# Kernel tuning notes

Hardware: AMD Instinct MI355X
Metric: run time of the kernel (lower is better)

The kernel has to match this reference:

```python
"""Hybrid bidirectional encoder block: parallel token mixers (LongNet-style dilated sliding-window attention + differential attention) on one shared RMS-normalised input, merged by per-channel sigmoid gates (Griffin-style), followed by a squared-ReLU MLP and a final RMSNorm.

Inputs: x (BATCH, SEQ, D_MODEL) float32 plus per-layer weights stacked on a leading DEPTH axis.
Output: (BATCH, SEQ, D_MODEL).
"""
import math
import jax, jax.numpy as jnp
from jax import lax
import numpy as np

D_MODEL = 1024
BATCH = 16
SEQ = 4096
DEPTH = 1

HEAD_DIM = 64
HALF_DIM = HEAD_DIM // 2
A_HEADS = 8
A_WIDTH = A_HEADS * HEAD_DIM
DILATED_PATTERNS = ((128, 1), (512, 4), (2048, 16))
B_HEADS = 4
B_QK_WIDTH = B_HEADS * 2 * HEAD_DIM
B_V_WIDTH = B_HEADS * 2 * HEAD_DIM
IN_WIDTHS = (A_WIDTH, A_WIDTH, A_WIDTH, B_QK_WIDTH, B_QK_WIDTH, B_V_WIDTH, D_MODEL, D_MODEL)
IN_WIDTH = 3 * A_WIDTH + 2 * B_QK_WIDTH + B_V_WIDTH + 2 * D_MODEL
D_FF = 4 * D_MODEL
ROPE_THETA = 10000.0
NORM_EPS = 1e-6
SUBLN_EPS = 1e-5
Q_BLOCK = 128


def lambda_init_fn(layer):
    return 0.8 - 0.6 * math.exp(-0.3 * layer)


def rms_norm(x, g, eps):
    xf = x.astype(jnp.float32)
    y = xf * lax.rsqrt(jnp.mean(xf * xf, axis=-1, keepdims=True) + eps)
    return (y * g.astype(jnp.float32)).astype(x.dtype)


def rope_tables(seq, dtype):
    pos = jnp.arange(seq, dtype=jnp.float32)
    inv_freq = ROPE_THETA ** (-jnp.arange(0, HEAD_DIM, 2, dtype=jnp.float32) / HEAD_DIM)
    ang = pos[:, None] * inv_freq[None, :]
    ang = jnp.concatenate([ang, ang], axis=-1)
    return jnp.cos(ang).astype(dtype), jnp.sin(ang).astype(dtype)


def apply_rope(t, cos, sin):
    shp = t.shape
    t4 = t.reshape(shp[0], shp[1], -1, HEAD_DIM)
    rot = jnp.concatenate([-t4[..., HALF_DIM:], t4[..., :HALF_DIM]], axis=-1)
    out = t4 * cos[None, :, None, :] + rot * sin[None, :, None, :]
    return out.reshape(shp)


def banded_window_attention(q, k, v, half):
    """Centred sliding-window attention |i-j| <= half over (N, L, H, Dh) sequences.
    Queries in blocks of `half`, each block sees its own and both neighbouring key blocks.
    Returns output (N, L, H, Dh) and log-sum-exp (N, L, H) in float32."""
    n, L, h, dh = q.shape
    blk = half
    nb = -(-L // blk)
    lp = nb * blk
    qb = jnp.pad(q, ((0, 0), (0, lp - L), (0, 0), (0, 0))).reshape(n, nb, blk, h, dh)
    pad_kv = ((0, 0), (blk, lp - L + blk), (0, 0), (0, 0))
    kp = jnp.pad(k, pad_kv).reshape(n, nb + 2, blk, h, dh)
    vp = jnp.pad(v, pad_kv).reshape(n, nb + 2, blk, h, dh)
    kw = jnp.concatenate([kp[:, :-2], kp[:, 1:-1], kp[:, 2:]], axis=2)
    vw = jnp.concatenate([vp[:, :-2], vp[:, 1:-1], vp[:, 2:]], axis=2)
    qpos = jnp.arange(nb)[:, None] * blk + jnp.arange(blk)[None, :]
    kpos = (jnp.arange(nb)[:, None] - 1) * blk + jnp.arange(3 * blk)[None, :]
    rel = kpos[:, None, :] - qpos[:, :, None]
    valid = (jnp.abs(rel) <= half) & (kpos[:, None, :] >= 0) & (kpos[:, None, :] < L)
    scale = 1.0 / math.sqrt(dh)
    s = jnp.einsum('ncqhd,nckhd->nhcqk', qb, kw).astype(jnp.float32) * scale
    s = jnp.where(valid[None, None], s, -jnp.inf)
    lse = jax.nn.logsumexp(s, axis=-1)
    p = jnp.exp(s - lse[..., None])
    o = jnp.einsum('nhcqk,nckhd->ncqhd', p.astype(v.dtype), vw).reshape(n, lp, h, dh)[:, :L]
    lse = lse.transpose(0, 2, 3, 1).reshape(n, lp, h)[:, :L]
    return o, lse


def dilated_window_attention(q, k, v):
    """LongNet-style mixture of dilations, bidirectional. For each (window, dilation) pair the
    keys at offsets m*dilation, |m| <= window/(2*dilation), are gathered by stride (phase split
    of the sequence), attended, and the three partial outputs are combined weighted by their
    softmax denominators. q,k,v: (B, S, H, Dh)."""
    b, s, h, dh = q.shape
    outs, lses = [], []
    for window, dil in DILATED_PATTERNS:
        half = window // (2 * dil)
        ls = s // dil

        def to_phase(t):
            return t.reshape(b, ls, dil, h, dh).transpose(0, 2, 1, 3, 4).reshape(b * dil, ls, h, dh)

        o, lse = banded_window_attention(to_phase(q), to_phase(k), to_phase(v), half)
        outs.append(o.reshape(b, dil, ls, h, dh).transpose(0, 2, 1, 3, 4).reshape(b, s, h, dh))
        lses.append(lse.reshape(b, dil, ls, h).transpose(0, 2, 1, 3).reshape(b, s, h))
    w = jax.nn.softmax(jnp.stack(lses, axis=0), axis=0)
    return jnp.einsum('pbsh,pbshd->bshd', w.astype(q.dtype), jnp.stack(outs, axis=0))


def differential_attention(q, k, v, lam, lam_init, subln_g):
    """Bidirectional differential attention. q,k: (B, S, H, 2, Dh), v: (B, S, H, 2Dh).
    out = (softmax(q1 k1^T) - lam * softmax(q2 k2^T)) v, per-head RMSNorm, times (1 - lam_init).
    Queries swept in blocks of Q_BLOCK against all keys."""
    b, s, h, _, dh = q.shape
    nq = s // Q_BLOCK
    scale = 1.0 / math.sqrt(dh)
    qblocks = q.reshape(b, nq, Q_BLOCK, h, 2, dh).transpose(1, 0, 2, 3, 4, 5)

    def block(qb):
        sc = jnp.einsum('bqhcd,bkhcd->bhcqk', qb, k).astype(jnp.float32) * scale
        p = jax.nn.softmax(sc, axis=-1)
        pd = p[:, :, 0] - lam * p[:, :, 1]
        return jnp.einsum('bhqk,bkhe->bqhe', pd.astype(v.dtype), v)

    o = lax.map(block, qblocks)
    o = o.transpose(1, 0, 2, 3, 4).reshape(b, s, h, 2 * dh)
    return rms_norm(o, subln_g, SUBLN_EPS) * (1.0 - lam_init)


def setup_inputs(seed: int = 0) -> dict:
    key = jax.random.key(seed)
    ks = jax.random.split(key, 16)
    f32 = jnp.float32

    def nrm(k, shape, scale):
        return jax.random.normal(k, shape, f32) * scale

    return {
        "x": nrm(ks[0], (BATCH, SEQ, D_MODEL), 1.0),
        "w_in": nrm(ks[1], (DEPTH, D_MODEL, IN_WIDTH), D_MODEL ** -0.5),
        "w_branch_a": nrm(ks[2], (DEPTH, A_WIDTH, D_MODEL), A_WIDTH ** -0.5),
        "w_branch_b": nrm(ks[3], (DEPTH, B_V_WIDTH, D_MODEL), B_V_WIDTH ** -0.5),
        "w_out": nrm(ks[4], (DEPTH, D_MODEL, D_MODEL), D_MODEL ** -0.5),
        "lambda_q1": nrm(ks[5], (DEPTH, HEAD_DIM), 0.1),
        "lambda_k1": nrm(ks[6], (DEPTH, HEAD_DIM), 0.1),
        "lambda_q2": nrm(ks[7], (DEPTH, HEAD_DIM), 0.1),
        "lambda_k2": nrm(ks[8], (DEPTH, HEAD_DIM), 0.1),
        "diff_subln_g": 1.0 + nrm(ks[9], (DEPTH, 2 * HEAD_DIM), 0.02),
        "norm_mix_g": 1.0 + nrm(ks[10], (DEPTH, D_MODEL), 0.02),
        "norm_mlp_g": 1.0 + nrm(ks[11], (DEPTH, D_MODEL), 0.02),
        "w_ff1": nrm(ks[12], (DEPTH, D_MODEL, D_FF), D_MODEL ** -0.5),
        "w_ff2": nrm(ks[13], (DEPTH, D_FF, D_MODEL), D_FF ** -0.5),
        "norm_final_g": 1.0 + nrm(ks[14], (D_MODEL,), 0.02),
    }


def reference(x, w_in, w_branch_a, w_branch_b, w_out, lambda_q1, lambda_k1, lambda_q2, lambda_k2,
              diff_subln_g, norm_mix_g, norm_mlp_g, w_ff1, w_ff2, norm_final_g):
    b, s, _ = x.shape
    cos, sin = rope_tables(s, x.dtype)
    split_idx = np.cumsum(IN_WIDTHS)[:-1].tolist()
    for l in range(DEPTH):
        h_in = rms_norm(x, norm_mix_g[l], NORM_EPS)
        proj = h_in @ w_in[l]
        qa, ka, va, qb, kb, vb, ga, gb = jnp.split(proj, split_idx, axis=-1)
        qa = apply_rope(qa.reshape(b, s, A_HEADS, HEAD_DIM), cos, sin)
        ka = apply_rope(ka.reshape(b, s, A_HEADS, HEAD_DIM), cos, sin)
        va = va.reshape(b, s, A_HEADS, HEAD_DIM)
        qb = apply_rope(qb.reshape(b, s, B_HEADS, 2, HEAD_DIM), cos, sin)
        kb = apply_rope(kb.reshape(b, s, B_HEADS, 2, HEAD_DIM), cos, sin)
        vb = vb.reshape(b, s, B_HEADS, 2 * HEAD_DIM)

        ya = dilated_window_attention(qa, ka, va).reshape(b, s, A_WIDTH) @ w_branch_a[l]

        lam_init = lambda_init_fn(l)
        lam = (jnp.exp(jnp.sum(lambda_q1[l].astype(jnp.float32) * lambda_k1[l].astype(jnp.float32)))
               - jnp.exp(jnp.sum(lambda_q2[l].astype(jnp.float32) * lambda_k2[l].astype(jnp.float32)))
               + lam_init)
        yb = differential_attention(qb, kb, vb, lam, lam_init, diff_subln_g[l]).reshape(b, s, B_V_WIDTH) @ w_branch_b[l]

        merged = jax.nn.sigmoid(ga) * ya + jax.nn.sigmoid(gb) * yb
        x = x + merged @ w_out[l]

        h2 = rms_norm(x, norm_mlp_g[l], NORM_EPS)
        x = x + jnp.square(jax.nn.relu(h2 @ w_ff1[l])) @ w_ff2[l]
    return rms_norm(x, norm_final_g, NORM_EPS)
```

## Files before the change

kernel.hip:

```cpp
#include <hip/hip_runtime.h>
#include <hip/hip_cooperative_groups.h>
#include <cstdio>
#include <cstdint>
namespace cg = cooperative_groups;
namespace pg8 {
#define PG8_LAS __attribute__((address_space(3)))
typedef unsigned short bf16_t;
typedef short bf16x8 __attribute__((ext_vector_type(8)));
typedef float f32x4 __attribute__((ext_vector_type(4)));
typedef unsigned u32x4 __attribute__((ext_vector_type(4)));
constexpr int BM = 256, BK = 64, HALF = 128, HTB = HALF * BK * 2  , STAGE_BYTES = 8 * HTB, NXCD = 8, WGM = 8;

__host__ __device__ __forceinline__ int lds_byte(int r, int c) { const int st = (r >> 4) * 2 + (c >> 5), rr = r & 15, cc = c & 31, ob = rr * 64 + cc * 2; return st * 1024 + (ob ^ (((ob >> 9) & 1) << 5)); }
__host__ __device__ __forceinline__ void stage_rc(int b, int& R, int& C) { const int st = b / 1024, sb = b % 1024, swz = sb ^ (((sb >> 9) & 1) << 5); R = (st >> 1) * 16 + swz / 64; C = (st & 1) * 32 + (swz % 64) / 2; }
__host__ __device__ __forceinline__ int perm32(int rho) { const int n = rho >> 4, i = rho & 15; return 8 * (i >> 2) + 4 * n + (i & 3); }

struct Unit { int pm, pn; };
struct Gemm { const bf16_t* A; const bf16_t* Bt; int M, N, K; };

struct StaticOrder {
    int nM, nN, nwg, G, c;
    __host__ __device__ void init(int M, int N, int G_, int c_) { nM = M / BM; nN = N / BM; nwg = nM * nN; G = G_; c = c_; }
    __host__ __device__ bool next(int i, Unit& u) const {
        const long L = (long)i * G + c; if (L >= nwg) return false;
        int wgid = (int)L; { const int q = nwg / NXCD, r = nwg % NXCD, xcd = wgid % NXCD, off = wgid / NXCD; wgid = (xcd < r ? xcd * (q + 1) : r * (q + 1) + (xcd - r) * q) + off; }
        const int nig = WGM * nN, gid = wgid / nig, fm = gid * WGM, gsz = (nM - fm) < WGM ? (nM - fm) : WGM;
        u.pm = fm + ((wgid % nig) % gsz); u.pn = (wgid % nig) / gsz; return true;
    }
    __device__ __forceinline__ void a_ready(const Unit&) const {}
    __device__ __forceinline__ void done(const Unit&) const {}
};

__device__ __forceinline__ unsigned cvt_pk_bf16(float lo, float hi) { unsigned r; asm volatile("v_cvt_pk_bf16_f32 %0, %1, %2" : "=v"(r) : "v"(lo), "v"(hi)); return r; }
template <class Epi, class Sched, bool ALIGN_EPI = false, bool SP2 = false>
__device__ __forceinline__ void gemm_phase(PG8_LAS unsigned char* lds, const Gemm g, const Sched& S, const Epi& E) {
    const int tid = threadIdx.x, wid = __builtin_amdgcn_readfirstlane(tid >> 6), lane = tid & 63, wr = wid >> 2, wc = wid & 3, fr = lane & 15, fq = lane >> 4;
    const int K = g.K, nt = K / BK;
    unsigned voffA[2], voffB[2];
#pragma unroll
    for (int i = 0; i < 2; ++i) { int R, C; stage_rc(tid * 16 + i * 8192, R, C); const int Rb = Epi::PERM ? ((R & ~31) + perm32(R & 31)) : R;
        voffA[i] = (unsigned)(R * K + C) * 2u; voffB[i] = (unsigned)(Rb * K + C) * 2u; }
    const size_t kstep = (size_t)(BK * 2);
    const size_t hstep = (size_t)HALF * K * 2;
    const size_t tstep = 2 * hstep;
    const unsigned ldsw = (unsigned)wid * 1024u;
    const int aoff = lds_byte(wr * 64 + fr, fq * 8), boff = lds_byte(wc * 32 + fr, fq * 8);
#define PG8_SA(b, h) (((b) * 2 + (h)) * HTB)
#define PG8_SB(b, h) ((4 + (b) * 2 + (h)) * HTB)
#define PG8_STAGE(bufoff, gbase, voff) do { _Pragma("unroll") for (int _i = 0; _i < 2; ++_i) \
        __builtin_amdgcn_global_load_lds((const unsigned*)((const char*)(gbase) + (voff)[_i]), (PG8_LAS unsigned*)(lds + (bufoff) + ldsw + _i * 8192), 16, 0, 0); } while (0)
#define PG8_LDA(dst, b, h) do { _Pragma("unroll") for (int m = 0; m < 4; ++m) _Pragma("unroll") for (int k = 0; k < 2; ++k) dst[m][k] = *(const PG8_LAS bf16x8*)(lds + PG8_SA(b, h) + aoff + m * 2048 + k * 1024); } while (0)
#define PG8_LDB(dst, b, h) do { _Pragma("unroll") for (int n = 0; n < 2; ++n) _Pragma("unroll") for (int k = 0; k < 2; ++k) dst[n][k] = *(const PG8_LAS bf16x8*)(lds + PG8_SB(b, h) + boff + n * 2048 + k * 1024); } while (0)
#define PG8_MMA(ai, bj, At, Bt) do { __builtin_amdgcn_s_setprio(1); _Pragma("unroll") for (int m = 0; m < 4; ++m) _Pragma("unroll") for (int n = 0; n < 2; ++n) _Pragma("unroll") for (int k = 0; k < 2; ++k) \
        acc[ai][bj][m][n] = __builtin_amdgcn_mfma_f32_16x16x32_bf16(Bt[n][k], At[m][k], acc[ai][bj][m][n], 0, 0, 0); __builtin_amdgcn_s_setprio(0); } while (0)
#define PG8_WAIT_V(n) asm volatile("s_waitcnt vmcnt(" #n ")" ::: "memory")
#define PG8_WAIT_L(n) asm volatile("s_waitcnt lgkmcnt(" #n ")" ::: "memory")
#define PG8_BAR __builtin_amdgcn_s_barrier()
#define PG8_SCHED __builtin_amdgcn_sched_barrier(0)
    Unit cur, nxt; int ui = 0;
    if (!S.next(0, cur)) return;
    f32x4 acc[2][2][4][2];
#pragma unroll
    for (int a = 0; a < 2; ++a)
#pragma unroll
        for (int b = 0; b < 2; ++b)
#pragma unroll
            for (int m = 0; m < 4; ++m)
#pragma unroll
                for (int n = 0; n < 2; ++n) acc[a][b][m][n] = (f32x4){0.f, 0.f, 0.f, 0.f};
    bf16x8 At[4][2], B0[2][2], B1[2][2];
    const char* cA = (const char*)g.A + (size_t)cur.pm * tstep; const char* cB = (const char*)g.Bt + (size_t)cur.pn * tstep;
    S.a_ready(cur);
    if constexpr (SP2) {
        PG8_STAGE(PG8_SB(0, 0), cB, voffB); PG8_STAGE(PG8_SB(0, 1), cB + hstep, voffB); PG8_STAGE(PG8_SA(0, 0), cA, voffA); PG8_STAGE(PG8_SA(0, 1), cA + hstep, voffA);
        if (wr == 1) PG8_BAR;
        PG8_WAIT_V(2); PG8_BAR;
        PG8_STAGE(PG8_SB(1, 0), cB + kstep, voffB); PG8_STAGE(PG8_SA(1, 0), cA + kstep, voffA); PG8_STAGE(PG8_SB(1, 1), cB + hstep + kstep, voffB);
        PG8_WAIT_V(6); PG8_BAR;
    } else {
        PG8_STAGE(PG8_SB(0, 0), cB, voffB); PG8_STAGE(PG8_SA(0, 0), cA, voffA); PG8_STAGE(PG8_SB(0, 1), cB + hstep, voffB); PG8_STAGE(PG8_SA(0, 1), cA + hstep, voffA);
        if (wr == 1) PG8_BAR;
        PG8_WAIT_V(4); PG8_BAR;
        PG8_STAGE(PG8_SB(1, 0), cB + kstep, voffB); PG8_STAGE(PG8_SA(1, 0), cA + kstep, voffA); PG8_STAGE(PG8_SB(1, 1), cB + hstep + kstep, voffB);
        PG8_WAIT_V(6); PG8_BAR;
    }
    for (;;) {
        const bool has_next = S.next(ui + 1, nxt);
        const char* nA = has_next ? (const char*)g.A + (size_t)nxt.pm * tstep : cA; const char* nB = has_next ? (const char*)g.Bt + (size_t)nxt.pn * tstep : cB;
        int t_first = 0;
        if constexpr (SP2 && Epi::RELAX) { if (ui > 0) {
            size_t ks_ = kstep; asm volatile("" : "+s"(ks_));
            PG8_LDB(B0, 0, 0); PG8_LDB(B1, 0, 1); PG8_SCHED; PG8_LDA(At, 0, 0); PG8_STAGE(PG8_SA(1, 1), cA + ks_ + hstep, voffA);
            PG8_WAIT_V(24); PG8_WAIT_L(0); PG8_BAR; PG8_MMA(0, 0, At, B0); PG8_MMA(0, 1, At, B1); PG8_BAR; PG8_SCHED;
            PG8_LDA(At, 0, 1); PG8_STAGE(PG8_SB(0, 0), cB + 2 * ks_, voffB); PG8_STAGE(PG8_SB(0, 1), cB + 2 * ks_ + hstep, voffB); PG8_STAGE(PG8_SA(0, 0), cA + 2 * ks_, voffA);
            PG8_WAIT_V(24); PG8_WAIT_L(0); PG8_BAR; PG8_MMA(1, 0, At, B0); PG8_MMA(1, 1, At, B1); PG8_BAR; PG8_SCHED;
            PG8_LDB(B0, 1, 0); PG8_LDB(B1, 1, 1); PG8_SCHED; PG8_LDA(At, 1, 0); PG8_STAGE(PG8_SA(0, 1), cA + 2 * ks_ + hstep, voffA);
            PG8_WAIT_V(8); PG8_WAIT_L(0); PG8_BAR; PG8_MMA(0, 0, At, B0); PG8_MMA(0, 1, At, B1); PG8_BAR; PG8_SCHED;
            PG8_LDA(At, 1, 1); PG8_STAGE(PG8_SB(1, 0), cB + 3 * ks_, voffB); PG8_STAGE(PG8_SB(1, 1), cB + 3 * ks_ + hstep, voffB); PG8_STAGE(PG8_SA(1, 0), cA + 3 * ks_, voffA);
            PG8_WAIT_V(8); PG8_WAIT_L(0); PG8_BAR; PG8_MMA(1, 0, At, B0); PG8_MMA(1, 1, At, B1); PG8_BAR; PG8_SCHED;
            t_first = 2; } }
        for (int t = t_first; t < nt; t += 2) {
            if constexpr (Epi::MIDK) { if (t == (nt >> 1)) E.mid(acc, cur, wr, wc, fr, fq); }
            const bool last = (t == nt - 2);
            const char* a1 = cA + (size_t)(t + 1) * kstep;
            const char* a2 = last ? nA : cA + (size_t)(t + 2) * kstep; const char* b2 = last ? nB : cB + (size_t)(t + 2) * kstep;
            const char* a3 = a2 + kstep; const char* b3 = b2 + kstep;
            if (last && has_next) S.a_ready(nxt);
            if constexpr (SP2) {
            PG8_LDB(B0, 0, 0); PG8_LDB(B1, 0, 1); PG8_SCHED; PG8_LDA(At, 0, 0); PG8_STAGE(PG8_SA(1, 1), a1 + hstep, voffA);
            PG8_WAIT_V(8); PG8_WAIT_L(0); PG8_BAR; PG8_MMA(0, 0, At, B0); PG8_MMA(0, 1, At, B1); PG8_BAR; PG8_SCHED;
            PG8_LDA(At, 0, 1); PG8_STAGE(PG8_SB(0, 0), b2, voffB); PG8_STAGE(PG8_SB(0, 1), b2 + hstep, voffB); PG8_STAGE(PG8_SA(0, 0), a2, voffA);
            PG8_WAIT_V(8); PG8_WAIT_L(0); PG8_BAR; PG8_MMA(1, 0, At, B0); PG8_MMA(1, 1, At, B1); PG8_BAR; PG8_SCHED;
            PG8_LDB(B0, 1, 0); PG8_LDB(B1, 1, 1); PG8_SCHED; PG8_LDA(At, 1, 0); PG8_STAGE(PG8_SA(0, 1), a2 + hstep, voffA);
            PG8_WAIT_V(8); PG8_WAIT_L(0); PG8_BAR; PG8_MMA(0, 0, At, B0); PG8_MMA(0, 1, At, B1); PG8_BAR; PG8_SCHED;
            PG8_LDA(At, 1, 1); PG8_STAGE(PG8_SB(1, 0), b3, voffB); PG8_STAGE(PG8_SB(1, 1), b3 + hstep, voffB); PG8_STAGE(PG8_SA(1, 0), a3, voffA);
            PG8_WAIT_V(8); PG8_WAIT_L(0); PG8_BAR; PG8_MMA(1, 0, At, B0); PG8_MMA(1, 1, At, B1); PG8_BAR; PG8_SCHED;
            } else {
            PG8_LDB(B0, 0, 0); PG8_SCHED; PG8_LDA(At, 0, 0); PG8_STAGE(PG8_SA(1, 1), a1 + hstep, voffA);
            PG8_WAIT_L(8); PG8_BAR; PG8_WAIT_L(0); PG8_MMA(0, 0, At, B0); PG8_BAR; PG8_SCHED;
            PG8_LDB(B1, 0, 1); PG8_STAGE(PG8_SB(0, 0), b2, voffB);
            PG8_BAR; PG8_WAIT_L(0); PG8_MMA(0, 1, At, B1); PG8_BAR;
            PG8_LDA(At, 0, 1); PG8_STAGE(PG8_SA(0, 0), a2, voffA);
            PG8_BAR; PG8_WAIT_L(0); PG8_MMA(1, 0, At, B0); PG8_BAR; PG8_SCHED;
            PG8_STAGE(PG8_SB(0, 1), b2 + hstep, voffB);
            PG8_WAIT_V(6); PG8_BAR; PG8_MMA(1, 1, At, B1); PG8_BAR;
            PG8_LDB(B0, 1, 0); PG8_SCHED; PG8_LDA(At, 1, 0); PG8_STAGE(PG8_SA(0, 1), a2 + hstep, voffA);
            PG8_WAIT_L(8); PG8_BAR; PG8_WAIT_L(0); PG8_MMA(0, 0, At, B0); PG8_BAR; PG8_SCHED;
            PG8_LDB(B1, 1, 1); PG8_STAGE(PG8_SB(1, 0), b3, voffB);
            PG8_BAR; PG8_WAIT_L(0); PG8_MMA(0, 1, At, B1); PG8_BAR;
            PG8_LDA(At, 1, 1); PG8_STAGE(PG8_SA(1, 0), a3, voffA);
            PG8_BAR; PG8_WAIT_L(0); PG8_MMA(1, 0, At, B0); PG8_BAR; PG8_SCHED;
            PG8_STAGE(PG8_SB(1, 1), b3 + hstep, voffB);
            PG8_WAIT_V(6); PG8_BAR; PG8_MMA(1, 1, At, B1); PG8_BAR;
            }
// ... 112 lines not shown
    }
    for (int idx = (vcu * 512 + tid); idx < SEQ * 32; idx += G * 512) {
        const int pos = idx >> 5, i = idx & 31;
        const float inv = powf(10000.0f, -(float)(2 * i) / 64.0f);
        const float ang = (float)pos * inv;
        const double a = (double)ang;
        const double kq = rint(a * 0.63661977236758134308);
        const double r = fma(-kq, 1.57079632679489661923, a);
        const double r2 = r * r;
        double sp = 1.0 / 6227020800.0; sp = sp * r2 - 1.0 / 39916800.0; sp = sp * r2 + 1.0 / 362880.0; sp = sp * r2 - 1.0 / 5040.0; sp = sp * r2 + 1.0 / 120.0; sp = sp * r2 - 1.0 / 6.0; sp = sp * r2 + 1.0; sp *= r;
        double cp = 1.0 / 479001600.0; cp = cp * r2 - 1.0 / 3628800.0; cp = cp * r2 + 1.0 / 40320.0; cp = cp * r2 - 1.0 / 720.0; cp = cp * r2 + 1.0 / 24.0; cp = cp * r2 - 0.5; cp = cp * r2 + 1.0;
        const int q = ((int)kq) & 3;
        const double sv = (q == 0) ? sp : (q == 1) ? cp : (q == 2) ? -sp : -cp;
        const double cv = (q == 0) ? cp : (q == 1) ? -sp : (q == 2) ? -cp : sp;
        ((f32x2*)(ws + WS_ROPE))[idx] = (f32x2){(float)cv, (float)sv};
    }
    bf16* XN = (bf16*)(ws + WS_XN);
    f32x4 gv[4];
#pragma unroll
    for (int j = 0; j < 4; ++j) gv[j] = ((const f32x4*)A.g_mix)[lane + 64 * j];
    for (int m = gw; m < M; m += NGW) {
        const f32x4* xr = (const f32x4*)(A.x + (size_t)m * DM) + lane;
        f32x4 v[4]; float s = 0.f;
#pragma unroll
        for (int j = 0; j < 4; ++j) { v[j] = xr[64 * j]; s += (v[j].x * v[j].x + v[j].y * v[j].y) + (v[j].z * v[j].z + v[j].w * v[j].w); }
        const float rstd = 1.0f / sqrtf(wave_sum(s) * (1.0f / DM) + 1e-6f);
        u32x2* o8 = (u32x2*)(XN + (size_t)m * DM) + lane;
#pragma unroll
        for (int j = 0; j < 4; ++j) { u32x2 w; w.x = pk2(v[j].x * rstd * gv[j].x, v[j].y * rstd * gv[j].y); w.y = pk2(v[j].z * rstd * gv[j].z, v[j].w * rstd * gv[j].w); o8[64 * j] = w; }
    }
}

struct EpiIn {
    static constexpr bool PERM = true, AFTER_DRAIN = false, MIDK = false, RELAX = true;
    unsigned char* ws;
    __device__ __forceinline__ void operator()(const f32x4 (&acc)[2][2][4][2], const pg8::Unit& u, int wr, int wc, int fr, int fq) const {
        const int pn = u.pn, row0 = u.pm * 256 + wr * 64 + fr;
        if (pn >= 12) {
            unsigned char* dst = (unsigned char*)(ws + (pn >= 16 ? WS_SGB : WS_SGA)); const int colt = ((pn - 12) & 3) * 256 + wc * 32 + 8 * fq;
#pragma unroll
            for (int ai = 0; ai < 2; ++ai)
#pragma unroll
                for (int m = 0; m < 4; ++m) { unsigned char* rp = dst + (size_t)(row0 + ai * 128 + m * 16) * 1024 + colt;
#pragma unroll
                    for (int bj = 0; bj < 2; ++bj) { float sg[8];
#pragma unroll
                        for (int j = 0; j < 8; ++j) sg[j] = fmaxf(255.0f * __builtin_amdgcn_rcpf(1.0f + __builtin_amdgcn_exp2f(-1.4426950408889634f * acc[ai][bj][m][j >> 2][j & 3])), 1.0f);
                        u32x2 w; w.x = 0u; w.y = 0u;
                        w.x = __builtin_amdgcn_cvt_pk_u8_f32(sg[0], 0, w.x); w.x = __builtin_amdgcn_cvt_pk_u8_f32(sg[1], 1, w.x); w.x = __builtin_amdgcn_cvt_pk_u8_f32(sg[2], 2, w.x); w.x = __builtin_amdgcn_cvt_pk_u8_f32(sg[3], 3, w.x);
                        w.y = __builtin_amdgcn_cvt_pk_u8_f32(sg[4], 0, w.y); w.y = __builtin_amdgcn_cvt_pk_u8_f32(sg[5], 1, w.y); w.y = __builtin_amdgcn_cvt_pk_u8_f32(sg[6], 2, w.y); w.y = __builtin_amdgcn_cvt_pk_u8_f32(sg[7], 3, w.y);
                        *(u32x2*)(rp + bj * 128) = w; } }
        } else {
            const int reg = pn >> 1;
            bf16* dst = (bf16*)(ws + WS_QA + (size_t)reg * 64 * MiB);
            if (reg == 2 || reg == 5) {
                const int colt = (pn & 1) * 256 + wc * 32 + 8 * fq;
#pragma unroll
                for (int ai = 0; ai < 2; ++ai)
#pragma unroll
                    for (int m = 0; m < 4; ++m) { bf16* rp = dst + (size_t)(row0 + ai * 128 + m * 16) * 512 + colt;
#pragma unroll
                        for (int bj = 0; bj < 2; ++bj) { const f32x4 v0 = acc[ai][bj][m][0], v1 = acc[ai][bj][m][1];
                            u32x4 w; w.x = pk2(v0[0], v0[1]); w.y = pk2(v0[2], v0[3]); w.z = pk2(v1[0], v1[1]); w.w = pk2(v1[2], v1[3]); *(u32x4*)(rp + bj * 128) = w; } }
            } else {
                const float sc = (reg == 0 || reg == 3) ? QSCALE : 1.0f;
                const f32x4* rope = (const f32x4*)(ws + WS_ROPE);
                const int head = 4 * (pn & 1) + wc;
#pragma unroll
                for (int ai = 0; ai < 2; ++ai)
#pragma unroll
                    for (int m = 0; m < 4; ++m) { const int row = row0 + ai * 128 + m * 16, pos = row & (SEQ - 1);
                        const f32x4* tp = rope + ((pos * 32 + 8 * fq) >> 1);
                        const f32x4 t0 = tp[0], t1 = tp[1], t2 = tp[2], t3 = tp[3];
                        const float cs[8] = {t0[0], t0[2], t1[0], t1[2], t2[0], t2[2], t3[0], t3[2]}, sn[8] = {t0[1], t0[3], t1[1], t1[3], t2[1], t2[3], t3[1], t3[3]};
                        float o1[8], o2[8];
#pragma unroll
                        for (int j = 0; j < 8; ++j) { const float x1 = acc[ai][0][m][j >> 2][j & 3], x2 = acc[ai][1][m][j >> 2][j & 3];
                            o1[j] = (x1 * cs[j] - x2 * sn[j]) * sc; o2[j] = (x2 * cs[j] + x1 * sn[j]) * sc; }
                        bf16* rp = dst + (size_t)row * 512 + head * 64 + 8 * fq;
                        u32x4 w1, w2; w1.x = pk2(o1[0], o1[1]); w1.y = pk2(o1[2], o1[3]); w1.z = pk2(o1[4], o1[5]); w1.w = pk2(o1[6], o1[7]);
                        w2.x = pk2(o2[0], o2[1]); w2.y = pk2(o2[2], o2[3]); w2.z = pk2(o2[4], o2[5]); w2.w = pk2(o2[6], o2[7]);
                        *(u32x4*)rp = w1; *(u32x4*)(rp + 32) = w2; }
            }
        }
    }
};
__device__ __forceinline__ void unpack8(const u32x4 g, float (&f)[8]) { f[0] = bflo(g.x); f[1] = bfhi(g.x); f[2] = bflo(g.y); f[3] = bfhi(g.y); f[4] = bflo(g.z); f[5] = bfhi(g.z); f[6] = bflo(g.w); f[7] = bfhi(g.w); }
template <int PASS> struct EpiGate {
    static constexpr bool PERM = true, AFTER_DRAIN = false, MIDK = false, RELAX = true;
    const bf16* SG; bf16* MG;
    __device__ __forceinline__ void operator()(const f32x4 (&acc)[2][2][4][2], const pg8::Unit& u, int wr, int wc, int fr, int fq) const {
        const int row0 = u.pm * 256 + wr * 64 + fr, col0 = u.pn * 256 + wc * 32 + 8 * fq;
#pragma unroll
        for (int ai = 0; ai < 2; ++ai)
#pragma unroll
            for (int m = 0; m < 4; ++m) { const size_t off = (size_t)(row0 + ai * 128 + m * 16) * 1024 + col0;
#pragma unroll
                for (int bj = 0; bj < 2; ++bj) { const size_t o = off + bj * 128; const f32x4 v0 = acc[ai][bj][m][0], v1 = acc[ai][bj][m][1];
                    float g[8]; unpack8(*(const u32x4*)(SG + o), g);
                    float r[8] = {v0[0] * g[0], v0[1] * g[1], v0[2] * g[2], v0[3] * g[3], v1[0] * g[4], v1[1] * g[5], v1[2] * g[6], v1[3] * g[7]};
                    if (PASS == 1) { float p[8]; unpack8(*(const u32x4*)(MG + o), p);
#pragma unroll
                        for (int j = 0; j < 8; ++j) r[j] += p[j]; }
                    u32x4 w; w.x = pk2(r[0], r[1]); w.y = pk2(r[2], r[3]); w.z = pk2(r[4], r[5]); w.w = pk2(r[6], r[7]); *(u32x4*)(MG + o) = w; } }
    }
};
__device__ __forceinline__ void unpack8u(const u32x2 g, float (&f)[8]) {
    f[0] = (float)(g.x & 0xffu); f[1] = (float)((g.x >> 8) & 0xffu); f[2] = (float)((g.x >> 16) & 0xffu); f[3] = (float)(g.x >> 24);
    f[4] = (float)(g.y & 0xffu); f[5] = (float)((g.y >> 8) & 0xffu); f[6] = (float)((g.y >> 16) & 0xffu); f[7] = (float)(g.y >> 24);
}
struct EpiGate2 {
    static constexpr bool PERM = true, AFTER_DRAIN = false, MIDK = true, RELAX = false;
    const unsigned char* SGA_; const unsigned char* SGB_; bf16* MG;
    __device__ __forceinline__ void mid(f32x4 (&acc)[2][2][4][2], const pg8::Unit& u, int wr, int wc, int fr, int fq) const {
        int row0 = u.pm * 256 + wr * 64 + fr, col0 = u.pn * 256 + wc * 32 + 8 * fq;
        asm volatile("" : "+v"(row0), "+v"(col0));
#pragma unroll
        for (int ai = 0; ai < 2; ++ai)
#pragma unroll
            for (int m = 0; m < 4; ++m) { const size_t off = (size_t)(row0 + ai * 128 + m * 16) * 1024 + col0;
#pragma unroll
                for (int bj = 0; bj < 2; ++bj) { const size_t o = off + bj * 128; float ga[8], gb[8]; unpack8u(*(const u32x2*)(SGA_ + o), ga); unpack8u(*(const u32x2*)(SGB_ + o), gb);
#pragma unroll
                    for (int j = 0; j < 8; ++j) acc[ai][bj][m][j >> 2][j & 3] *= ga[j] * __builtin_amdgcn_rcpf(gb[j]);
                    asm volatile("" ::: "memory"); } }
    }
    __device__ __forceinline__ void operator()(const f32x4 (&acc)[2][2][4][2], const pg8::Unit& u, int wr, int wc, int fr, int fq) const {
        const int row0 = u.pm * 256 + wr * 64 + fr, col0 = u.pn * 256 + wc * 32 + 8 * fq;
#pragma unroll
        for (int ai = 0; ai < 2; ++ai)
#pragma unroll
            for (int m = 0; m < 4; ++m) { const size_t off = (size_t)(row0 + ai * 128 + m * 16) * 1024 + col0;
#pragma unroll
                for (int bj = 0; bj < 2; ++bj) { const size_t o = off + bj * 128; const f32x4 v0 = acc[ai][bj][m][0] * (1.0f / 255.0f), v1 = acc[ai][bj][m][1] * (1.0f / 255.0f);
                    float g[8]; unpack8u(*(const u32x2*)(SGB_ + o), g);
                    u32x4 w; w.x = pk2(v0[0] * g[0], v0[1] * g[1]); w.y = pk2(v0[2] * g[2], v0[3] * g[3]); w.z = pk2(v1[0] * g[4], v1[1] * g[5]); w.w = pk2(v1[2] * g[6], v1[3] * g[7]); *(u32x4*)(MG + o) = w; } }
    }
};
struct EpiRes1 {
    static constexpr bool PERM = true, AFTER_DRAIN = false, MIDK = false, RELAX = false;
    const float* xi; bf16* xb; float* ssq;
    __device__ __forceinline__ void operator()(const f32x4 (&acc)[2][2][4][2], const pg8::Unit& u, int wr, int wc, int fr, int fq) const {
        const int row0 = u.pm * 256 + wr * 64 + fr, col0 = u.pn * 256 + wc * 32 + 8 * fq;
#pragma unroll
        for (int ai = 0; ai < 2; ++ai)
#pragma unroll
            for (int m = 0; m < 4; ++m) { const int row = row0 + ai * 128 + m * 16; const size_t off = (size_t)row * 1024 + col0; float ss = 0.f;
#pragma unroll
                for (int bj = 0; bj < 2; ++bj) { const size_t o = off + bj * 128;
                    const f32x4 v0 = *(const f32x4*)(xi + o) + acc[ai][bj][m][0], v1 = *(const f32x4*)(xi + o + 4) + acc[ai][bj][m][1];
                    ss += (v0[0] * v0[0] + v0[1] * v0[1]) + (v0[2] * v0[2] + v0[3] * v0[3]) + (v1[0] * v1[0] + v1[1] * v1[1]) + (v1[2] * v1[2] + v1[3] * v1[3]);
                    u32x4 w; w.x = pk2(v0[0], v0[1]); w.y = pk2(v0[2], v0[3]); w.z = pk2(v1[0], v1[1]); w.w = pk2(v1[2], v1[3]); *(u32x4*)(xb + o) = w; }
                ss += __shfl_xor(ss, 16); ss += __shfl_xor(ss, 32);
                if (fq == 0) ssq[(size_t)row * 16 + u.pn * 4 + wc] = ss; }
    }
};
struct EpiFF1 {
    static constexpr bool PERM = true, AFTER_DRAIN = false, MIDK = false, RELAX = true;
    bf16* H;
    __device__ __forceinline__ void operator()(const f32x4 (&acc)[2][2][4][2], const pg8::Unit& u, int wr, int wc, int fr, int fq) const {
        const int row0 = u.pm * 256 + wr * 64 + fr, col0 = u.pn * 256 + wc * 32 + 8 * fq;
#pragma unroll
        for (int ai = 0; ai < 2; ++ai)
#pragma unroll
            for (int m = 0; m < 4; ++m) { bf16* rp = H + (size_t)(row0 + ai * 128 + m * 16) * DFF + col0;
#pragma unroll
                for (int bj = 0; bj < 2; ++bj) { f32x4 v0 = acc[ai][bj][m][0], v1 = acc[ai][bj][m][1];
#pragma unroll
                    for (int j = 0; j < 4; ++j) { const float t0 = fmaxf(v0[j], 0.f), t1 = fmaxf(v1[j], 0.f); v0[j] = t0 * t0; v1[j] = t1 * t1; }
                    u32x4 w; w.x = pk2(v0[0], v0[1]); w.y = pk2(v0[2], v0[3]); w.z = pk2(v1[0], v1[1]); w.w = pk2(v1[2], v1[3]); *(u32x4*)(rp + bj * 128) = w; } }
    }
};
struct EpiRes2 {
    static constexpr bool PERM = true, AFTER_DRAIN = false, MIDK = false, RELAX = false;
    const bf16* xb; const float* ssq1; float* xo; float* ssq2;
    __device__ __forceinline__ void operator()(const f32x4 (&acc)[2][2][4][2], const pg8::Unit& u, int wr, int wc, int fr, int fq) const {
        const int row0 = u.pm * 256 + wr * 64 + fr, col0 = u.pn * 256 + wc * 32 + 8 * fq;
#pragma unroll
        for (int ai = 0; ai < 2; ++ai)
#pragma unroll
            for (int m = 0; m < 4; ++m) { const int row = row0 + ai * 128 + m * 16; const size_t off = (size_t)row * 1024 + col0;
                const f32x4 pt = *(const f32x4*)(ssq1 + (size_t)row * 16 + 4 * fq); float s = (pt[0] + pt[1]) + (pt[2] + pt[3]);
                s += __shfl_xor(s, 16); s += __shfl_xor(s, 32);
                const float r2 = 1.0f / (s * (1.0f / DM) + 1e-6f);
                float ss = 0.f;
#pragma unroll
                for (int bj = 0; bj < 2; ++bj) { const size_t o = off + bj * 128; float x1[8]; unpack8(*(const u32x4*)(xb + o), x1);
                    const f32x4 a0 = acc[ai][bj][m][0], a1 = acc[ai][bj][m][1];
                    const f32x4 v0 = {x1[0] + r2 * a0[0], x1[1] + r2 * a0[1], x1[2] + r2 * a0[2], x1[3] + r2 * a0[3]}, v1 = {x1[4] + r2 * a1[0], x1[5] + r2 * a1[1], x1[6] + r2 * a1[2], x1[7] + r2 * a1[3]};
                    ss += (v0[0] * v0[0] + v0[1] * v0[1]) + (v0[2] * v0[2] + v0[3] * v0[3]) + (v1[0] * v1[0] + v1[1] * v1[1]) + (v1[2] * v1[2] + v1[3] * v1[3]);
                    *(f32x4*)(xo + o) = v0; *(f32x4*)(xo + o + 4) = v1; }
                ss += __shfl_xor(ss, 16); ss += __shfl_xor(ss, 32);
                if (fq == 0) ssq2[(size_t)row * 16 + u.pn * 4 + wc] = ss; }
    }
};

struct EpiFinal {
    static constexpr bool PERM = true, AFTER_DRAIN = false, MIDK = false, RELAX = false;
    const bf16* xb; const float* ssq1; float* out; const float* gfin; float* slot; unsigned* cnt; LAS unsigned char* xl;
    __device__ __forceinline__ void operator()(const f32x4 (&acc_)[2][2][4][2], const pg8::Unit& u, int wr, int wc, int fr, int fq) const {
        f32x4 (&acc)[2][2][4][2] = const_cast<f32x4 (&)[2][2][4][2]>(acc_);
        const int tid = threadIdx.x, lane = tid & 63, wid = tid >> 6;
        const int row0 = u.pm * 256 + wr * 64 + fr, col0 = u.pn * 256 + wc * 32 + 8 * fq;
        LAS float* P = (LAS float*)xl; LAS float* S = (LAS float*)(xl + 4096); LAS unsigned* flag = (LAS unsigned*)(xl + 5120);
#pragma unroll
        for (int ai = 0; ai < 2; ++ai)
#pragma unroll
            for (int m = 0; m < 4; ++m) { const int rl = ai * 128 + wr * 64 + m * 16 + fr, row = u.pm * 256 + rl;
                const f32x4 pt = *(const f32x4*)(ssq1 + (size_t)row * 16 + 4 * fq); float s = (pt[0] + pt[1]) + (pt[2] + pt[3]);
                s += __shfl_xor(s, 16); s += __shfl_xor(s, 32);
                const float r2 = 1.0f / (s * (1.0f / DM) + 1e-6f);
                float ss = 0.f;
#pragma unroll
                for (int bj = 0; bj < 2; ++bj) { float x1[8]; unpack8(*(const u32x4*)(xb + (size_t)row * 1024 + col0 + bj * 128), x1);
#pragma unroll
                    for (int j = 0; j < 8; ++j) { const float v = x1[j] + r2 * acc[ai][bj][m][j >> 2][j & 3]; acc[ai][bj][m][j >> 2][j & 3] = v; ss += v * v; } }
                ss += __shfl_xor(ss, 16); ss += __shfl_xor(ss, 32);
                if (fq == 0) P[rl * 4 + wc] = ss; }
        asm volatile("s_waitcnt lgkmcnt(0)" ::: "memory"); __builtin_amdgcn_s_barrier(); asm volatile("" ::: "memory");
        const int prow = wid * 32 + (lane & 31);
        if (lane < 32) { const float t = (P[prow * 4 + 0] + P[prow * 4 + 1]) + (P[prow * 4 + 2] + P[prow * 4 + 3]);
            __hip_atomic_store(slot + ((size_t)(u.pm * 256 + prow) * 4 + u.pn), t, __ATOMIC_RELAXED, __HIP_MEMORY_SCOPE_AGENT); }
        asm volatile("s_waitcnt vmcnt(0)" ::: "memory");
        if (lane == 0) __hip_atomic_fetch_add(cnt + 64 * u.pm, 1u, __ATOMIC_RELAXED, __HIP_MEMORY_SCOPE_AGENT);
        if (wid == 0) { unsigned sp = 0;
            while ((unsigned)__builtin_amdgcn_readfirstlane(__hip_atomic_load(cnt + 64 * u.pm, __ATOMIC_RELAXED, __HIP_MEMORY_SCOPE_AGENT)) < 32u) { __builtin_amdgcn_s_sleep(2); if (++sp > (1u << 12)) break; }
            __builtin_amdgcn_fence(__ATOMIC_ACQUIRE, "agent");
            if (lane == 0) flag[0] = 1u; }
        asm volatile("s_waitcnt vmcnt(0) lgkmcnt(0)" ::: "memory"); __builtin_amdgcn_s_barrier(); asm volatile("" ::: "memory");
        if (lane < 32) { const float* sl = slot + (size_t)(u.pm * 256 + prow) * 4; float t = 0.f;
#pragma unroll
// ... 150 lines not shown
    const int qb = unit & 31, hd = (unit >> 5) & 3, b = unit >> 7, q0 = qb * 128;
    const bf16* QB = (const bf16*)(ws + WS_QB); const bf16* KB = (const bf16*)(ws + WS_KB); const bf16* VB = (const bf16*)(ws + WS_VB); bf16* OB = (bf16*)(ws + WS_ATTA);
    const size_t rowb = (size_t)b * SEQ;
    const size_t qrow = rowb + q0 + 32 * w + r;
    bf16x8 qf[4];
#pragma unroll
    for (int ks = 0; ks < 4; ++ks) qf[ks] = *(const bf16x8*)(QB + qrow * 512 + hd * 128 + c * 64 + 16 * ks + 8 * h);
    const int rot = (qb * 2) & 63;
    const bf16* kg = KB + (rowb + lane) * 512 + hd * 128 + wid * 8;
    const bf16* vg0 = VB + (rowb + (wid & 3) * 16 + (lane >> 2)) * 512 + hd * 128 + (wid >> 2) * 32 + (lane & 3) * 8;
    const unsigned ldsb = (unsigned)(unsigned long)lds;
    const unsigned kd = ldsb + wid * BK_CH, vd0 = ldsb + 2 * BK_IMG + (wid >> 2) * BV_DB + (wid & 3) * 1024;
#define B_DMA(t, boff) do { const size_t go = (size_t)(((t) + rot) & 63) * 64 * 512; \
        GLDS16(kg + go, kd + (boff)); GLDS16(kg + go + 64, kd + BK_IMG + (boff)); GLDS16(vg0 + go, vd0 + (boff)); GLDS16(vg0 + go + 64, vd0 + 2 * BV_DB + (boff)); } while (0)
#define B_WAITBAR() do { asm volatile("s_waitcnt vmcnt(0)" ::: "memory"); __syncthreads(); } while (0)
#define B_QK(boff, S0, S1) do { const LAS unsigned char* kb_ = lds + (boff) + koff; _Pragma("unroll") for (int ks = 0; ks < 4; ++ks) { \
        const bf16x8 a0 = *(const LAS bf16x8*)(kb_ + 2 * ks * BK_CH), a1 = *(const LAS bf16x8*)(kb_ + 2 * ks * BK_CH + 512); \
        S0 = MFMA32(a0, qf[ks], S0); S1 = MFMA32(a1, qf[ks], S1); } } while (0)
    const int i16 = lane & 15, qd = i16 >> 2, pp = i16 & 3, blk = (lane >> 4) & 1;
    const int voff = 2 * BK_IMG + (4 * h + qd) * 64 + blk * 32 + pp * 8, koff = c * BK_IMG + h * BK_CH + r * 16;
    constexpr int NT = SEQ / 64;
    B_DMA(0, 0); B_DMA(1, BBUF);
    B_WAITBAR();
    f32x16 n0 = {}, n1 = {};
    B_QK(0, n0, n1);
    float mrow = fmaxf(n0[0], n1[0]);
#pragma unroll
    for (int i = 1; i < 16; ++i) mrow = fmaxf(mrow, fmaxf(n0[i], n1[i]));
    mrow = fmaxf(mrow, xhalf(mrow));
    f32x16 negm;
#pragma unroll
    for (int i = 0; i < 16; ++i) { negm[i] = -mrow; n0[i] -= mrow; n1[i] -= mrow; }
    f32x16 o[4] = {}; float l = 0.f;
    f32x16 e0, r1; float lp = 0.f;
#pragma unroll
    for (int i = 0; i < 16; ++i) { e0[i] = __builtin_amdgcn_exp2f(n0[i]); lp += e0[i]; }
    r1 = n1;
#define SB() __builtin_amdgcn_sched_barrier(0)
#define B_ITER(t, bcur, bnext, bnn) do { \
        if ((t) + 2 < NT) B_DMA((t) + 2, bnn); \
        bf16x8 kf[8]; \
        if ((t) + 1 < NT) { const LAS unsigned char* kb_ = lds + (bnext) + koff; \
            _Pragma("unroll") for (int ks = 0; ks < 4; ++ks) { kf[2 * ks] = *(const LAS bf16x8*)(kb_ + 2 * ks * BK_CH); kf[2 * ks + 1] = *(const LAS bf16x8*)(kb_ + 2 * ks * BK_CH + 512); } } \
        bf16x8 pf[4]; pf[0] = pack8(e0, 0); pf[1] = pack8(e0, 1); \
        SB(); \
          \
        if ((t) + 1 < NT) { n0 = negm; n1 = negm; \
            _Pragma("unroll") for (int ks = 0; ks < 4; ++ks) { n0 = MFMA32(kf[2 * ks], qf[ks], n0); n1 = MFMA32(kf[2 * ks + 1], qf[ks], n1); } } \
        float lsum = lp; \
        _Pragma("unroll") for (int i = 0; i < 16; ++i) { r1[i] = __builtin_amdgcn_exp2f(r1[i]); lsum += r1[i]; } \
        pf[2] = pack8(r1, 0); pf[3] = pack8(r1, 1); \
        l += lsum; \
        SB(); \
          \
        const LAS unsigned char* vb_ = lds + (bcur) + voff; \
        _Pragma("unroll") for (int kk = 0; kk < 4; ++kk) \
        _Pragma("unroll") for (int db = 0; db < 4; ++db) { const LAS unsigned char* a = vb_ + db * BV_DB + kk * 1024; \
                const bf16x8 vf = cat8(vtr(a), vtr(a + 512)); o[db] = MFMA32(vf, pf[kk], o[db]); } \
        if ((t) + 1 < NT) { lp = 0.f; _Pragma("unroll") for (int i = 0; i < 16; ++i) { e0[i] = __builtin_amdgcn_exp2f(n0[i]); lp += e0[i]; } } \
          \
        if (__any(lsum > 0x1p40f)) { float ls2 = lsum + xhalf(lsum); const float d = ls2 > 0x1p40f ? floorf(__builtin_amdgcn_logf(ls2)) : 0.f, f = __builtin_amdgcn_exp2f(-d); l *= f; lp *= f; \
            _Pragma("unroll") for (int i = 0; i < 16; ++i) { negm[i] -= d; n1[i] -= d; e0[i] *= f; } \
            _Pragma("unroll") for (int db = 0; db < 4; ++db) _Pragma("unroll") for (int i = 0; i < 16; ++i) o[db][i] *= f; } \
        r1 = n1; \
        B_WAITBAR(); } while (0)
    for (int t3 = 0; t3 < NT - 1; t3 += 3) {
        B_ITER(t3, 0, BBUF, 2 * BBUF);
        B_ITER(t3 + 1, BBUF, 2 * BBUF, 0);
        B_ITER(t3 + 2, 2 * BBUF, 0, BBUF);
    }
    B_ITER(NT - 1, 0, BBUF, 2 * BBUF);
#undef B_ITER
#undef B_QK
#undef B_DMA
    l += xhalf(l);
    const float rl = 1.0f / l;
    LAS float* ex = (LAS float*)lds + w * 4096 + lane;
    if (c == 1) {
#pragma unroll
        for (int db = 0; db < 4; ++db)
#pragma unroll
            for (int i = 0; i < 16; ++i) ex[(db * 16 + i) * 64] = o[db][i] * rl;
    }
    __syncthreads();
    if (c == 0) {
        float ss = 0.f;
#pragma unroll
        for (int db = 0; db < 4; ++db)
#pragma unroll
            for (int i = 0; i < 16; ++i) { const float v = o[db][i] * rl - lam * ex[(db * 16 + i) * 64]; o[db][i] = v; ss += v * v; }
        ss += xhalf(ss);
        const float rs = 0.8f / sqrtf(ss * (1.0f / 128.0f) + 1e-5f);
        bf16* op = OB + qrow * 1024 + 512 + hd * 128 + 8 * h;
#pragma unroll
        for (int db = 0; db < 4; ++db)
#pragma unroll
            for (int gp = 0; gp < 2; ++gp) {
// ... 63 lines not shown
            const unsigned tg = og / nx;
            if (og + 1u == (tg + 1u) * nx) xb_add(&bar[XB_TOPGEN], 1u);
            else XB_SPIN(xb_ld(&bar[XB_TOPGEN]) == tg, bar);
            __builtin_amdgcn_fence(__ATOMIC_ACQUIRE, "agent");
            xb_add(&bar[XB_XGEN(b.x)], 1u);
            asm volatile("s_waitcnt vmcnt(0)" ::: "memory");
        } else {
            XB_SPIN(xb_ld(&bar[XB_XGEN(b.x)]) == gen, bar);
            __builtin_amdgcn_fence(__ATOMIC_ACQUIRE, "agent");
            asm volatile("s_waitcnt vmcnt(0)" ::: "memory");
        }
    }
    __syncthreads();
}


__global__ void __launch_bounds__(512, 2) fwd_kernel(Args A) {
    extern __shared__ __attribute__((aligned(16))) unsigned char lds_raw[];
    LAS unsigned char* lds = (LAS unsigned char*)lds_raw;
    const int G = gridDim.x, bx = blockIdx.x, tid = threadIdx.x;
    const int vcu = (G % 8 == 0) ? (bx % 8) * (G / 8) + bx / 8 : bx;
    unsigned char* ws = A.ws;
    const int lo = A.ph_lo, hi = A.ph_hi;
    volatile LAS unsigned* MISC = (volatile LAS unsigned*)(lds + 151552);
    if (tid < 16) MISC[tid] = 0u;
    __syncthreads();
    if (lo == -12345) cg::this_grid().sync();
    XcdBarrier bar = xcd_barrier_post((unsigned*)(ws + WS_CTL), MISC + 8);
#define IN(k) (lo <= (k) && (k) < hi)
#define SEAM(k) do { if (IN(k) && IN((k) + 1)) xcd_barrier(bar); } while (0)
    if (IN(0)) p0_prologue(A, lds, vcu, G);
    SEAM(0);
    if (IN(1)) {
        pg8::Gemm g{(const bf16*)(ws + WS_XN), (const bf16*)(ws + WS_WIN), M, INW, 1024}; pg8::StaticOrder S; S.init(M, INW, G, bx);
        EpiIn E{ws};
        pg8::gemm_phase<EpiIn, pg8::StaticOrder, true, true>(lds, g, S, E);
    }
    SEAM(1);
    if (IN(2)) attnA_phase(lds, ws, vcu, G);
    SEAM(2);
    if (IN(3)) {
        attnA_combine(ws, vcu, G);
        float d1 = 0.f, d2 = 0.f;
        for (int i = 0; i < 64; ++i) { d1 += A.lq1[i] * A.lk1[i]; d2 += A.lq2[i] * A.lk2[i]; }
        const float lam = expf(d1) - expf(d2) + 0.2f;
        if (tid >= 256) __builtin_amdgcn_s_setprio(1);
        for (int u = vcu; u < BATCH * 4 * 32; u += G) attnB_unit(lds, ws, u, lam, A.subln_g);
        __builtin_amdgcn_s_setprio(0);
    }
    SEAM(3);
    if (IN(4)) {
        pg8::Gemm g{(const bf16*)(ws + WS_ATTA), (const bf16*)(ws + WS_WA), M, 1024, 1024}; pg8::StaticOrder S; S.init(M, 1024, G, bx);
        EpiGate2 E{(const unsigned char*)(ws + WS_SGA), (const unsigned char*)(ws + WS_SGB), (bf16*)(ws + WS_MERGED)};
        pg8::gemm_phase<EpiGate2, pg8::StaticOrder, true, true>(lds, g, S, E);
    }
    SEAM(4);
    if (IN(5)) {
        pg8::Gemm g{(const bf16*)(ws + WS_MERGED), (const bf16*)(ws + WS_WOUT), M, 1024, 1024}; pg8::StaticOrder S; S.init(M, 1024, G, bx);
        EpiRes1 E{A.x, (bf16*)(ws + WS_X1B), (float*)(ws + WS_SSQ1)};
        pg8::gemm_phase<EpiRes1, pg8::StaticOrder, true, true>(lds, g, S, E);
    }
    SEAM(5);
    if (IN(6)) {
        pg8::Gemm g{(const bf16*)(ws + WS_X1B), (const bf16*)(ws + WS_W1), M, DFF, 1024}; pg8::StaticOrder S; S.init(M, DFF, G, bx);
        EpiFF1 E{(bf16*)(ws + WS_H)};
        pg8::gemm_phase<EpiFF1, pg8::StaticOrder, true, true>(lds, g, S, E);
    }
// ... 42 lines not shown
```

Baseline: 3.140 ms.

## Drop relaxed GEMM prologue, unpipeline attnB exp, tune input-GEMM group width

Removes the RELAX early-K-step path that overlapped the next tile's first K iterations in the SP2 GEMM loop, so every tile runs the plain loop from t=0. The differential-attention inner loop stops computing the next block's exp a step ahead and instead exponentiates the current scores inside the iteration, which shortens register lifetimes but exposes exp latency to the MFMA chain. StaticOrder gains a configurable group width, and the input projection GEMM uses 4 instead of 8 to change L2 tile reuse. Together these trade software pipelining for lower register pressure and a different tile traversal order.

After: 3.107 ms (median of 2 runs). About the same (-1.0%).

```diff
diff --git a/kernel.hip b/kernel.hip
--- a/kernel.hip
+++ b/kernel.hip
@@ -19,12 +19,12 @@
 struct Gemm { const bf16_t* A; const bf16_t* Bt; int M, N, K; };
 
 struct StaticOrder {
-    int nM, nN, nwg, G, c;
-    __host__ __device__ void init(int M, int N, int G_, int c_) { nM = M / BM; nN = N / BM; nwg = nM * nN; G = G_; c = c_; }
+    int nM, nN, nwg, G, c, wgm;
+    __host__ __device__ void init(int M, int N, int G_, int c_, int wgm_ = WGM) { nM = M / BM; nN = N / BM; nwg = nM * nN; G = G_; c = c_; wgm = wgm_; }
     __host__ __device__ bool next(int i, Unit& u) const {
         const long L = (long)i * G + c; if (L >= nwg) return false;
         int wgid = (int)L; { const int q = nwg / NXCD, r = nwg % NXCD, xcd = wgid % NXCD, off = wgid / NXCD; wgid = (xcd < r ? xcd * (q + 1) : r * (q + 1) + (xcd - r) * q) + off; }
-        const int nig = WGM * nN, gid = wgid / nig, fm = gid * WGM, gsz = (nM - fm) < WGM ? (nM - fm) : WGM;
+        const int nig = wgm * nN, gid = wgid / nig, fm = gid * wgm, gsz = (nM - fm) < wgm ? (nM - fm) : wgm;
         u.pm = fm + ((wgid % nig) % gsz); u.pn = (wgid % nig) / gsz; return true;
     }
     __device__ __forceinline__ void a_ready(const Unit&) const {}
@@ -87,19 +87,7 @@
     for (;;) {
         const bool has_next = S.next(ui + 1, nxt);
         const char* nA = has_next ? (const char*)g.A + (size_t)nxt.pm * tstep : cA; const char* nB = has_next ? (const char*)g.Bt + (size_t)nxt.pn * tstep : cB;
-        int t_first = 0;
-        if constexpr (SP2 && Epi::RELAX) { if (ui > 0) {
-            size_t ks_ = kstep; asm volatile("" : "+s"(ks_));
-            PG8_LDB(B0, 0, 0); PG8_LDB(B1, 0, 1); PG8_SCHED; PG8_LDA(At, 0, 0); PG8_STAGE(PG8_SA(1, 1), cA + ks_ + hstep, voffA);
-            PG8_WAIT_V(24); PG8_WAIT_L(0); PG8_BAR; PG8_MMA(0, 0, At, B0); PG8_MMA(0, 1, At, B1); PG8_BAR; PG8_SCHED;
-            PG8_LDA(At, 0, 1); PG8_STAGE(PG8_SB(0, 0), cB + 2 * ks_, voffB); PG8_STAGE(PG8_SB(0, 1), cB + 2 * ks_ + hstep, voffB); PG8_STAGE(PG8_SA(0, 0), cA + 2 * ks_, voffA);
-            PG8_WAIT_V(24); PG8_WAIT_L(0); PG8_BAR; PG8_MMA(1, 0, At, B0); PG8_MMA(1, 1, At, B1); PG8_BAR; PG8_SCHED;
-            PG8_LDB(B0, 1, 0); PG8_LDB(B1, 1, 1); PG8_SCHED; PG8_LDA(At, 1, 0); PG8_STAGE(PG8_SA(0, 1), cA + 2 * ks_ + hstep, voffA);
-            PG8_WAIT_V(8); PG8_WAIT_L(0); PG8_BAR; PG8_MMA(0, 0, At, B0); PG8_MMA(0, 1, At, B1); PG8_BAR; PG8_SCHED;
-            PG8_LDA(At, 1, 1); PG8_STAGE(PG8_SB(1, 0), cB + 3 * ks_, voffB); PG8_STAGE(PG8_SB(1, 1), cB + 3 * ks_ + hstep, voffB); PG8_STAGE(PG8_SA(1, 0), cA + 3 * ks_, voffA);
-            PG8_WAIT_V(8); PG8_WAIT_L(0); PG8_BAR; PG8_MMA(1, 0, At, B0); PG8_MMA(1, 1, At, B1); PG8_BAR; PG8_SCHED;
-            t_first = 2; } }
-        for (int t = t_first; t < nt; t += 2) {
+        for (int t = 0; t < nt; t += 2) {
             if constexpr (Epi::MIDK) { if (t == (nt >> 1)) E.mid(acc, cur, wr, wc, fr, fq); }
             const bool last = (t == nt - 2);
             const char* a1 = cA + (size_t)(t + 1) * kstep;
@@ -278,7 +266,7 @@
 }
 
 struct EpiIn {
-    static constexpr bool PERM = true, AFTER_DRAIN = false, MIDK = false, RELAX = true;
+    static constexpr bool PERM = true, AFTER_DRAIN = false, MIDK = false;
     unsigned char* ws;
     __device__ __forceinline__ void operator()(const f32x4 (&acc)[2][2][4][2], const pg8::Unit& u, int wr, int wc, int fr, int fq) const {
         const int pn = u.pn, row0 = u.pm * 256 + wr * 64 + fr;
@@ -333,7 +321,7 @@
 };
 __device__ __forceinline__ void unpack8(const u32x4 g, float (&f)[8]) { f[0] = bflo(g.x); f[1] = bfhi(g.x); f[2] = bflo(g.y); f[3] = bfhi(g.y); f[4] = bflo(g.z); f[5] = bfhi(g.z); f[6] = bflo(g.w); f[7] = bfhi(g.w); }
 template <int PASS> struct EpiGate {
-    static constexpr bool PERM = true, AFTER_DRAIN = false, MIDK = false, RELAX = true;
+    static constexpr bool PERM = true, AFTER_DRAIN = false, MIDK = false;
     const bf16* SG; bf16* MG;
     __device__ __forceinline__ void operator()(const f32x4 (&acc)[2][2][4][2], const pg8::Unit& u, int wr, int wc, int fr, int fq) const {
         const int row0 = u.pm * 256 + wr * 64 + fr, col0 = u.pn * 256 + wc * 32 + 8 * fq;
@@ -356,7 +344,7 @@
     f[4] = (float)(g.y & 0xffu); f[5] = (float)((g.y >> 8) & 0xffu); f[6] = (float)((g.y >> 16) & 0xffu); f[7] = (float)(g.y >> 24);
 }
 struct EpiGate2 {
-    static constexpr bool PERM = true, AFTER_DRAIN = false, MIDK = true, RELAX = false;
+    static constexpr bool PERM = true, AFTER_DRAIN = false, MIDK = true;
     const unsigned char* SGA_; const unsigned char* SGB_; bf16* MG;
     __device__ __forceinline__ void mid(f32x4 (&acc)[2][2][4][2], const pg8::Unit& u, int wr, int wc, int fr, int fq) const {
         int row0 = u.pm * 256 + wr * 64 + fr, col0 = u.pn * 256 + wc * 32 + 8 * fq;
@@ -384,7 +372,7 @@
     }
 };
 struct EpiRes1 {
-    static constexpr bool PERM = true, AFTER_DRAIN = false, MIDK = false, RELAX = false;
+    static constexpr bool PERM = true, AFTER_DRAIN = false, MIDK = false;
     const float* xi; bf16* xb; float* ssq;
     __device__ __forceinline__ void operator()(const f32x4 (&acc)[2][2][4][2], const pg8::Unit& u, int wr, int wc, int fr, int fq) const {
         const int row0 = u.pm * 256 + wr * 64 + fr, col0 = u.pn * 256 + wc * 32 + 8 * fq;
@@ -402,7 +390,7 @@
     }
 };
 struct EpiFF1 {
-    static constexpr bool PERM = true, AFTER_DRAIN = false, MIDK = false, RELAX = true;
+    static constexpr bool PERM = true, AFTER_DRAIN = false, MIDK = false;
     bf16* H;
     __device__ __forceinline__ void operator()(const f32x4 (&acc)[2][2][4][2], const pg8::Unit& u, int wr, int wc, int fr, int fq) const {
         const int row0 = u.pm * 256 + wr * 64 + fr, col0 = u.pn * 256 + wc * 32 + 8 * fq;
@@ -418,7 +406,7 @@
     }
 };
 struct EpiRes2 {
-    static constexpr bool PERM = true, AFTER_DRAIN = false, MIDK = false, RELAX = false;
+    static constexpr bool PERM = true, AFTER_DRAIN = false, MIDK = false;
     const bf16* xb; const float* ssq1; float* xo; float* ssq2;
     __device__ __forceinline__ void operator()(const f32x4 (&acc)[2][2][4][2], const pg8::Unit& u, int wr, int wc, int fr, int fq) const {
         const int row0 = u.pm * 256 + wr * 64 + fr, col0 = u.pn * 256 + wc * 32 + 8 * fq;
@@ -442,7 +430,7 @@
 };
 
 struct EpiFinal {
-    static constexpr bool PERM = true, AFTER_DRAIN = false, MIDK = false, RELAX = false;
+    static constexpr bool PERM = true, AFTER_DRAIN = false, MIDK = false;
     const bf16* xb; const float* ssq1; float* out; const float* gfin; float* slot; unsigned* cnt; LAS unsigned char* xl;
     __device__ __forceinline__ void operator()(const f32x4 (&acc_)[2][2][4][2], const pg8::Unit& u, int wr, int wc, int fr, int fq) const {
         f32x4 (&acc)[2][2][4][2] = const_cast<f32x4 (&)[2][2][4][2]>(acc_);
@@ -659,37 +647,29 @@
 #pragma unroll
     for (int i = 0; i < 16; ++i) { negm[i] = -mrow; n0[i] -= mrow; n1[i] -= mrow; }
     f32x16 o[4] = {}; float l = 0.f;
-    f32x16 e0, r1; float lp = 0.f;
-#pragma unroll
-    for (int i = 0; i < 16; ++i) { e0[i] = __builtin_amdgcn_exp2f(n0[i]); lp += e0[i]; }
-    r1 = n1;
 #define SB() __builtin_amdgcn_sched_barrier(0)
 #define B_ITER(t, bcur, bnext, bnn) do { \
         if ((t) + 2 < NT) B_DMA((t) + 2, bnn); \
-        bf16x8 kf[8]; \
+        f32x16 s0 = n0, s1 = n1; bf16x8 kf[8]; \
         if ((t) + 1 < NT) { const LAS unsigned char* kb_ = lds + (bnext) + koff; \
             _Pragma("unroll") for (int ks = 0; ks < 4; ++ks) { kf[2 * ks] = *(const LAS bf16x8*)(kb_ + 2 * ks * BK_CH); kf[2 * ks + 1] = *(const LAS bf16x8*)(kb_ + 2 * ks * BK_CH + 512); } } \
-        bf16x8 pf[4]; pf[0] = pack8(e0, 0); pf[1] = pack8(e0, 1); \
         SB(); \
-          \
+        float lsum = 0.f; bf16x8 pf[4]; \
+        _Pragma("unroll") for (int i = 0; i < 16; ++i) { s0[i] = __builtin_amdgcn_exp2f(s0[i]); lsum += s0[i]; } \
+        pf[0] = pack8(s0, 0); pf[1] = pack8(s0, 1); \
+        SB(); \
         if ((t) + 1 < NT) { n0 = negm; n1 = negm; \
             _Pragma("unroll") for (int ks = 0; ks < 4; ++ks) { n0 = MFMA32(kf[2 * ks], qf[ks], n0); n1 = MFMA32(kf[2 * ks + 1], qf[ks], n1); } } \
-        float lsum = lp; \
-        _Pragma("unroll") for (int i = 0; i < 16; ++i) { r1[i] = __builtin_amdgcn_exp2f(r1[i]); lsum += r1[i]; } \
-        pf[2] = pack8(r1, 0); pf[3] = pack8(r1, 1); \
+        _Pragma("unroll") for (int i = 0; i < 16; ++i) { s1[i] = __builtin_amdgcn_exp2f(s1[i]); lsum += s1[i]; } \
+        pf[2] = pack8(s1, 0); pf[3] = pack8(s1, 1); \
         l += lsum; \
-        SB(); \
-          \
         const LAS unsigned char* vb_ = lds + (bcur) + voff; \
         _Pragma("unroll") for (int kk = 0; kk < 4; ++kk) \
         _Pragma("unroll") for (int db = 0; db < 4; ++db) { const LAS unsigned char* a = vb_ + db * BV_DB + kk * 1024; \
                 const bf16x8 vf = cat8(vtr(a), vtr(a + 512)); o[db] = MFMA32(vf, pf[kk], o[db]); } \
-        if ((t) + 1 < NT) { lp = 0.f; _Pragma("unroll") for (int i = 0; i < 16; ++i) { e0[i] = __builtin_amdgcn_exp2f(n0[i]); lp += e0[i]; } } \
-          \
-        if (__any(lsum > 0x1p40f)) { float ls2 = lsum + xhalf(lsum); const float d = ls2 > 0x1p40f ? floorf(__builtin_amdgcn_logf(ls2)) : 0.f, f = __builtin_amdgcn_exp2f(-d); l *= f; lp *= f; \
-            _Pragma("unroll") for (int i = 0; i < 16; ++i) { negm[i] -= d; n1[i] -= d; e0[i] *= f; } \
+        if (__any(lsum > 0x1p40f)) { float ls2 = lsum + xhalf(lsum); const float d = ls2 > 0x1p40f ? floorf(__builtin_amdgcn_logf(ls2)) : 0.f, f = __builtin_amdgcn_exp2f(-d); l *= f; \
+            _Pragma("unroll") for (int i = 0; i < 16; ++i) { negm[i] -= d; n0[i] -= d; n1[i] -= d; } \
             _Pragma("unroll") for (int db = 0; db < 4; ++db) _Pragma("unroll") for (int i = 0; i < 16; ++i) o[db][i] *= f; } \
-        r1 = n1; \
         B_WAITBAR(); } while (0)
     for (int t3 = 0; t3 < NT - 1; t3 += 3) {
         B_ITER(t3, 0, BBUF, 2 * BBUF);
@@ -819,7 +799,7 @@
     if (IN(0)) p0_prologue(A, lds, vcu, G);
     SEAM(0);
     if (IN(1)) {
-        pg8::Gemm g{(const bf16*)(ws + WS_XN), (const bf16*)(ws + WS_WIN), M, INW, 1024}; pg8::StaticOrder S; S.init(M, INW, G, bx);
+        pg8::Gemm g{(const bf16*)(ws + WS_XN), (const bf16*)(ws + WS_WIN), M, INW, 1024}; pg8::StaticOrder S; S.init(M, INW, G, bx, 4);
         EpiIn E{ws};
         pg8::gemm_phase<EpiIn, pg8::StaticOrder, true, true>(lds, g, S, E);
     }
```
